# Kernel optimization log

Measured on AMD Instinct MI355X. Metric: run time of the kernel, lower is better.

## Reference

```python
"""Hybrid causal decoder trunk, DEPTH layers over all SEQ positions.

Even layers: one combined input projection whose columns feed two parallel mixers,
  A = chunked causal gMLP spatial gating (4 channel groups x 128, chunks of 128 positions)
  B = RWKV-7 time mixing (8 heads x 64, data-dependent decay, vector-valued delta-rule state)
  outputs concatenated -> one output projection.
Odd layers: C = dilated sliding-window attention (16 heads x 64, NoPE), every head uses the
  three (window, dilation) patterns (128,1), (512,4), (2048,16) with keys gathered by stride,
  the three partial attentions combined weighted by their softmax denominators.
Every layer: pre-RMSNorm mixer + residual, then pre-RMSNorm gated FFN with causal depthwise
conv (width 3) between up-projection and activation + residual. Final RMSNorm.
Input x: (BATCH, SEQ, D_MODEL) float32. Output: (BATCH, SEQ, D_MODEL).
"""
import jax, jax.numpy as jnp
from jax import lax
import numpy as np

D_MODEL = 1024
BATCH = 1
SEQ = 16384
DEPTH = 2

N_EVEN = (DEPTH + 1) // 2
N_ODD = DEPTH // 2

A_WIDTH = D_MODEL // 2
A_GROUP = 128
A_GROUPS = A_WIDTH // A_GROUP
A_CHUNK = 128
LN_EPS = 1e-5
B_WIDTH = D_MODEL // 2
B_HEAD = 64
B_HEADS = B_WIDTH // B_HEAD
LORA_W = 64
LORA_A = 64
LORA_G = 128
GN_EPS = 64e-5
SHIFT_W = 3 * B_WIDTH + LORA_W + LORA_A + LORA_G
EVEN_IN = 2 * A_WIDTH + SHIFT_W
C_HEAD = 64
C_HEADS = D_MODEL // C_HEAD
C_PATTERNS = ((128, 1), (512, 4), (2048, 16))
Q_BLOCK = 128
NEG_INF = -1e30
D_FF = 2816
CONV_WIDTH = 3
RMS_EPS = 1e-6


def rmsnorm(x, g):
    xf = x.astype(jnp.float32)
    y = xf * lax.rsqrt(jnp.mean(xf * xf, axis=-1, keepdims=True) + RMS_EPS)
    return (y * g.astype(jnp.float32)).astype(x.dtype)


def shift_prev(h):
    return jnp.pad(h, ((0, 0), (1, 0), (0, 0)))[:, :-1]


def chunked_spatial_gating(u, v, ln_g, ln_b, w_s, b_s):
    bsz, t_len, _ = v.shape
    vf = v.astype(jnp.float32)
    mean = jnp.mean(vf, axis=-1, keepdims=True)
    var = jnp.mean(jnp.square(vf - mean), axis=-1, keepdims=True)
    vn = (vf - mean) * lax.rsqrt(var + LN_EPS) * ln_g.astype(jnp.float32) + ln_b.astype(jnp.float32)
    vc = vn.reshape(bsz, t_len // A_CHUNK, A_CHUNK, A_GROUPS, A_GROUP)
    causal = jnp.tril(jnp.ones((A_CHUNK, A_CHUNK), jnp.float32))
    mixed = jnp.einsum('gts,bnsgc->bntgc', w_s.astype(jnp.float32) * causal, vc)
    mixed = mixed + b_s.astype(jnp.float32).T[None, None, :, :, None]
    return u * mixed.reshape(bsz, t_len, A_WIDTH).astype(u.dtype)


def rwkv7_time_mix(p, mu, w0, w2, a0, a2, g2, k_k, k_a, r_k, gn_g, gn_b):
    bsz, t_len, _ = p.shape
    p = p + (shift_prev(p) - p) * mu
    cuts = np.cumsum([B_WIDTH, B_WIDTH, B_WIDTH, LORA_W, LORA_A])
    r, k, v, lw, la, lg = jnp.split(p, [int(c) for c in cuts], axis=-1)
    w = -jax.nn.softplus(-(w0 + jnp.tanh(lw) @ w2)) - 0.5
    decay = jnp.exp(-jnp.exp(w.astype(jnp.float32)))
    a = jax.nn.sigmoid(a0 + la @ a2)
    g = jax.nn.sigmoid(lg) @ g2

    def heads(z):
        return z.reshape(bsz, t_len, B_HEADS, B_HEAD).astype(jnp.float32)

    kk = heads(k * k_k)
    kk = kk * lax.rsqrt(jnp.maximum(jnp.sum(kk * kk, -1, keepdims=True), 1e-24))
    k = k * (1.0 + (a - 1.0) * k_a)
    rh, kh, vh, ah, wh = heads(r), heads(k), heads(v), heads(a), decay.reshape(bsz, t_len, B_HEADS, B_HEAD)

    def step(S, inp):
        r_t, w_t, k_t, v_t, kk_t, a_t = inp
        sa = jnp.einsum('bhvk,bhk->bhv', S, -kk_t)
        S = (S * w_t[:, :, None, :] + sa[..., None] * (kk_t * a_t)[:, :, None, :]
             + v_t[..., None] * k_t[:, :, None, :])
        return S, jnp.einsum('bhvk,bhk->bhv', S, r_t)

    tm = lambda z: jnp.swapaxes(z, 0, 1)
    S0 = jnp.zeros((bsz, B_HEADS, B_HEAD, B_HEAD), jnp.float32)
    _, o = lax.scan(step, S0, (tm(rh), tm(wh), tm(kh), tm(vh), tm(kk), tm(ah)))
    o = tm(o)
    mean = jnp.mean(o, -1, keepdims=True)
    var = jnp.mean(jnp.square(o - mean), -1, keepdims=True)
    o = ((o - mean) * lax.rsqrt(var + GN_EPS) * gn_g.reshape(B_HEADS, B_HEAD).astype(jnp.float32)
         + gn_b.reshape(B_HEADS, B_HEAD).astype(jnp.float32))
    bonus = jnp.sum(rh * kh * r_k.astype(jnp.float32), -1, keepdims=True) * vh
    out = (o + bonus).reshape(bsz, t_len, B_WIDTH).astype(p.dtype)
    return out * g


def dilated_attention(q, k, v):
    bsz, t_len = q.shape[:2]
    qf = q.astype(jnp.float32) * (C_HEAD ** -0.5)
    kf = k.astype(jnp.float32)
    vf = v.astype(jnp.float32)

    def block(t0):
        qb = lax.dynamic_slice_in_dim(qf, t0, Q_BLOCK, axis=1)
        i = t0 + jnp.arange(Q_BLOCK)
        outs, lses = [], []
        for window, dil in C_PATTERNS:
            j = jnp.arange(window // dil + 1)
            pos = i[:, None] - dil * j[None, :]
            valid = pos >= 0
            idx = jnp.maximum(pos, 0)
            kg = jnp.take(kf, idx, axis=1)
            vg = jnp.take(vf, idx, axis=1)
            s = jnp.einsum('bihd,bijhd->bhij', qb, kg)
            s = jnp.where(valid[None, None], s, NEG_INF)
            lse = jax.nn.logsumexp(s, axis=-1)
            pr = jnp.exp(s - lse[..., None])
            outs.append(jnp.einsum('bhij,bijhd->bihd', pr, vg))
            lses.append(lse)
        wts = jax.nn.softmax(jnp.stack(lses), axis=0)
        wts = jnp.transpose(wts, (0, 1, 3, 2))[..., None]
        return jnp.sum(wts * jnp.stack(outs), axis=0)

    starts = jnp.arange(t_len // Q_BLOCK) * Q_BLOCK
    ob = lax.map(block, starts)
    out = jnp.swapaxes(ob, 0, 1).reshape(bsz, t_len, C_HEADS * C_HEAD)
    return out.astype(q.dtype)


def conv_glu_ffn(h, w_up, conv_w, conv_b, w_down):
    z = h @ w_up
    z1 = shift_prev(z)
    z2 = shift_prev(z1)
    z = conv_w[0] * z2 + conv_w[1] * z1 + conv_w[2] * z + conv_b
    gate, val = jnp.split(z, 2, axis=-1)
    return (jax.nn.silu(gate) * val) @ w_down


def setup_inputs(seed: int = 0) -> dict:
    key = jax.random.key(seed)
    cnt = [0]

    def nk():
        cnt[0] += 1
        return jax.random.fold_in(key, cnt[0])

    def nrm(shape, scale):
        return scale * jax.random.normal(nk(), shape, jnp.float32)

    def gain(shape):
        return 1.0 + 0.02 * jax.random.normal(nk(), shape, jnp.float32)

    def unif(shape, lo, hi):
        return jax.random.uniform(nk(), shape, jnp.float32, lo, hi)

    D, E, O = D_MODEL, N_EVEN, N_ODD
    return {
        "x": nrm((BATCH, SEQ, D), 1.0),
        "ev_norm": gain((E, D)),
        "ev_w_in": nrm((E, D, EVEN_IN), D ** -0.5),
        "ev_ln_g": gain((E, A_WIDTH)),
        "ev_ln_b": nrm((E, A_WIDTH), 0.02),
        "ev_w_s": nrm((E, A_GROUPS, A_CHUNK, A_CHUNK), A_CHUNK ** -0.5),
        "ev_b_s": gain((E, A_GROUPS, A_CHUNK)),
        "ev_mu": unif((E, SHIFT_W), 0.0, 1.0),
        "ev_w0": unif((E, B_WIDTH), -6.5, -1.5),
        "ev_w2": nrm((E, LORA_W, B_WIDTH), 0.5 * LORA_W ** -0.5),
        "ev_a0": nrm((E, B_WIDTH), 0.1),
        "ev_a2": nrm((E, LORA_A, B_WIDTH), 0.5 * LORA_A ** -0.5),
        "ev_g2": nrm((E, LORA_G, B_WIDTH), LORA_G ** -0.5),
        "ev_k_k": 0.85 + nrm((E, B_WIDTH), 0.02),
        "ev_k_a": gain((E, B_WIDTH)),
        "ev_r_k": nrm((E, B_HEADS, B_HEAD), 0.1),
        "ev_gn_g": gain((E, B_WIDTH)),
        "ev_gn_b": nrm((E, B_WIDTH), 0.02),
        "ev_w_out": nrm((E, D, D), D ** -0.5),
        "od_norm": gain((O, D)),
        "od_w_qkv": nrm((O, D, 3 * D), D ** -0.5),
        "od_w_out": nrm((O, D, D), D ** -0.5),
        "ff_norm": gain((DEPTH, D)),
        "ff_w_up": nrm((DEPTH, D, 2 * D_FF), D ** -0.5),
        "ff_conv_w": nrm((DEPTH, CONV_WIDTH, 2 * D_FF), CONV_WIDTH ** -0.5),
        "ff_conv_b": nrm((DEPTH, 2 * D_FF), 0.02),
        "ff_w_down": nrm((DEPTH, D_FF, D), D_FF ** -0.5),
        "final_norm": gain((D,)),
    }


def reference(x, ev_norm, ev_w_in, ev_ln_g, ev_ln_b, ev_w_s, ev_b_s, ev_mu, ev_w0, ev_w2,
              ev_a0, ev_a2, ev_g2, ev_k_k, ev_k_a, ev_r_k, ev_gn_g, ev_gn_b, ev_w_out,
              od_norm, od_w_qkv, od_w_out, ff_norm, ff_w_up, ff_conv_w, ff_conv_b, ff_w_down,
              final_norm):
    bsz, t_len, _ = x.shape
    for layer in range(DEPTH):
        j = layer // 2
        if layer % 2 == 0:
            h = rmsnorm(x, ev_norm[j])
            p = h @ ev_w_in[j]
            y_a = chunked_spatial_gating(p[..., :A_WIDTH], p[..., A_WIDTH:2 * A_WIDTH],
                                         ev_ln_g[j], ev_ln_b[j], ev_w_s[j], ev_b_s[j])
            y_b = rwkv7_time_mix(p[..., 2 * A_WIDTH:], ev_mu[j], ev_w0[j], ev_w2[j], ev_a0[j],
                                 ev_a2[j], ev_g2[j], ev_k_k[j], ev_k_a[j], ev_r_k[j],
                                 ev_gn_g[j], ev_gn_b[j])
            x = x + jnp.concatenate([y_a, y_b], axis=-1) @ ev_w_out[j]
        else:
            h = rmsnorm(x, od_norm[j])
            qkv = (h @ od_w_qkv[j]).reshape(bsz, t_len, 3, C_HEADS, C_HEAD)
            y = dilated_attention(qkv[:, :, 0], qkv[:, :, 1], qkv[:, :, 2])
            x = x + y @ od_w_out[j]
        x = x + conv_glu_ffn(rmsnorm(x, ff_norm[layer]), ff_w_up[layer], ff_conv_w[layer],
                             ff_conv_b[layer], ff_w_down[layer])
    return rmsnorm(x, final_norm)
```

## Files before the change

### kernel.hip

```cpp
#include <hip/hip_runtime.h>
#include <hip/hip_cooperative_groups.h>
#include <cstdio>
#include <cstdint>
namespace cg = cooperative_groups;
namespace pg8 {
#define PG8_LAS __attribute__((address_space(3)))
typedef unsigned short bf16_t;
typedef short bf16x8 __attribute__((ext_vector_type(8)));
typedef float f32x4 __attribute__((ext_vector_type(4)));
typedef unsigned u32x4 __attribute__((ext_vector_type(4)));
constexpr int BM = 256, BK = 64, HALF = 128, HTB = HALF * BK * 2  , STAGE_BYTES = 8 * HTB, NXCD = 8, WGM = 8;

__host__ __device__ __forceinline__ int lds_byte(int r, int c) { const int st = (r >> 4) * 2 + (c >> 5), rr = r & 15, cc = c & 31, ob = rr * 64 + cc * 2; return st * 1024 + (ob ^ (((ob >> 9) & 1) << 5)); }
__host__ __device__ __forceinline__ void stage_rc(int b, int& R, int& C) { const int st = b / 1024, sb = b % 1024, swz = sb ^ (((sb >> 9) & 1) << 5); R = (st >> 1) * 16 + swz / 64; C = (st & 1) * 32 + (swz % 64) / 2; }
__host__ __device__ __forceinline__ int perm32(int rho) { const int n = rho >> 4, i = rho & 15; return 8 * (i >> 2) + 4 * n + (i & 3); }

struct Unit { int pm, pn; };
struct Gemm { const bf16_t* A; const bf16_t* Bt; int M, N, K; long tA, hA, tB, hB; int remapA; };

struct StaticOrder {
    int nM, nN, nwg, G, c;
    __host__ __device__ void init(int M, int N, int G_, int c_) { nM = M / BM; nN = N / BM; nwg = nM * nN; G = G_; c = c_; }
    __host__ __device__ void init2(int nM_, int nN_, int G_, int c_) { nM = nM_; nN = nN_; nwg = nM * nN; G = G_; c = c_; }
    __host__ __device__ bool next(int i, Unit& u) const {
// ... 355 lines not shown
        for (int ct = 0; ct < 8; ++ct) { const bf16x8 bfr = *(const LAS bf16x8*)(Vt + (16 * ct + r) * 136 + ks * 32 + q4 * 8); acc[ct] = MFMA16(af, bfr, acc[ct]); }
    }
#pragma unroll
    for (int ct = 0; ct < 8; ++ct)
#pragma unroll
        for (int e = 0; e < 4; ++e) {
            const int t = 16 * wave + 4 * q4 + e, c = 16 * ct + r;
            const float mixed = acc[ct][e] + b_s[g * 128 + t];
            const float u = bf2f(P[(size_t)(t0 + t) * EIN + g * 128 + c]);
            Y[(size_t)(t0 + t) * D + g * 128 + c] = (bf16)f2bf(u * mixed);
        }
    __syncthreads();
}

struct RwkvW { const float *mu, *w0, *a0, *k_k, *k_a, *r_k; const bf16 *w2t, *a2t, *g2t; };
__device__ __forceinline__ float shifted(const bf16* P, int t, int col, float mu) {
    const float cur = bf2f(P[(size_t)t * EIN + col]); const float prev = t > 0 ? bf2f(P[(size_t)(t - 1) * EIN + col]) : 0.f; return cur + (prev - cur) * mu;
}
__device__ __forceinline__ void rwkv_prep_item(LAS unsigned char* lds, int item, int tid, int wave, int lane, const bf16* P, const RwkvW& W,
                                               float* LD, bf16* KK, bf16* BB, bf16* KP, bf16* RR, bf16* VV, bf16* GG, float* BS) {
    const int t0 = item * 64;
    LAS bf16* Xl = (LAS bf16*)lds;
    for (int idx = tid; idx < 64 * 256; idx += 512) {
        const int t = idx >> 8, j = idx & 255;
        const float ps = shifted(P, t0 + t, 1024 + 1536 + j, W.mu[1536 + j]);
        const float val = j < 64 ? tanhf(ps) : (j < 128 ? ps : 1.0f / (1.0f + __expf(-ps)));
        Xl[t * 264 + j] = (bf16)f2bf(val);
    }
    __syncthreads();
    const int h = wave, r = lane & 15, q4 = lane >> 4;
    for (int tt = 0; tt < 4; ++tt) {
        f32x4 aW[4], aA[4], aG[4];
#pragma unroll
        for (int ct = 0; ct < 4; ++ct) { aW[ct] = (f32x4){0.f, 0.f, 0.f, 0.f}; aA[ct] = aW[ct]; aG[ct] = aW[ct]; }
#pragma unroll
        for (int ks = 0; ks < 2; ++ks) {
            const bf16x8 xw = *(const LAS bf16x8*)(Xl + (16 * tt + r) * 264 + ks * 32 + q4 * 8);
            const bf16x8 xa = *(const LAS bf16x8*)(Xl + (16 * tt + r) * 264 + 64 + ks * 32 + q4 * 8);
#pragma unroll
            for (int ct = 0; ct < 4; ++ct) {
                const bf16x8 yw = *(const bf16x8*)(W.w2t + (size_t)(h * 64 + 16 * ct + r) * 64 + ks * 32 + q4 * 8);
                const bf16x8 ya = *(const bf16x8*)(W.a2t + (size_t)(h * 64 + 16 * ct + r) * 64 + ks * 32 + q4 * 8);
                aW[ct] = MFMA16(xw, yw, aW[ct]); aA[ct] = MFMA16(xa, ya, aA[ct]);
            }
        }
#pragma unroll
        for (int ks = 0; ks < 4; ++ks) {
            const bf16x8 xg = *(const LAS bf16x8*)(Xl + (16 * tt + r) * 264 + 128 + ks * 32 + q4 * 8);
#pragma unroll
            for (int ct = 0; ct < 4; ++ct) {
                const bf16x8 yg = *(const bf16x8*)(W.g2t + (size_t)(h * 64 + 16 * ct + r) * 128 + ks * 32 + q4 * 8);
                aG[ct] = MFMA16(xg, yg, aG[ct]);
            }
        }
#pragma unroll
        for (int e = 0; e < 4; ++e) {
            const int t = t0 + 16 * tt + 4 * q4 + e;
            float kkr[4], av[4]; float ss = 0.f, bon = 0.f;
#pragma unroll
            for (int ct = 0; ct < 4; ++ct) {
                const int c = h * 64 + 16 * ct + r;
                const float r_ = shifted(P, t, 1024 + c, W.mu[c]);
                const float k_ = shifted(P, t, 1024 + 512 + c, W.mu[512 + c]);
                const float v_ = shifted(P, t, 1024 + 1024 + c, W.mu[1024 + c]);
                const float xw = -(W.w0[c] + aW[ct][e]);
                const float sp = xw > 20.f ? xw : log1pf(__expf(xw));
                const float wv = -sp - 0.5f;
                const float ld = -__expf(wv);
                const float a = 1.0f / (1.0f + __expf(-(W.a0[c] + aA[ct][e])));
                const float kr = k_ * W.k_k[c];
                const float kp = k_ * (1.0f + (a - 1.0f) * W.k_a[c]);
                kkr[ct] = kr; av[ct] = a; ss += kr * kr; bon += r_ * kp * W.r_k[c];
                const size_t o = (size_t)t * BW + c;
                LD[o] = ld; KP[o] = (bf16)f2bf(kp); RR[o] = (bf16)f2bf(r_); VV[o] = (bf16)f2bf(v_); GG[o] = (bf16)f2bf(aG[ct][e]);
            }
#pragma unroll
            for (int o = 1; o < 16; o <<= 1) { ss += __shfl_xor(ss, o); bon += __shfl_xor(bon, o); }
            const float inv = 1.0f / sqrtf(fmaxf(ss, 1e-24f));
#pragma unroll
            for (int ct = 0; ct < 4; ++ct) {
                const int c = h * 64 + 16 * ct + r; const size_t o = (size_t)t * BW + c;
                const float kk = kkr[ct] * inv;
                KK[o] = (bf16)f2bf(kk); BB[o] = (bf16)f2bf(kk * av[ct]);
            }
            if (r == 0) BS[(size_t)t * 8 + h] = bon;
        }
    }
    __syncthreads();
}

struct ScanRegs { unsigned short kk[8], bb[8], kp[8], rr[8], vv[8]; float ld[8]; };
__device__ __forceinline__ void scan_load(ScanRegs& R, int t0, int hc, int hv, const float* LD, const bf16* KK, const bf16* BB, const bf16* KP, const bf16* RR, const bf16* VV) {
#pragma unroll
    for (int i = 0; i < 8; ++i) { const size_t o = (size_t)(t0 + i) * BW;
        R.kk[i] = KK[o + hc]; R.bb[i] = BB[o + hc]; R.kp[i] = KP[o + hc]; R.rr[i] = RR[o + hc]; R.ld[i] = LD[o + hc]; R.vv[i] = VV[o + hv]; }
}
__device__ __forceinline__ void rwkv_scan_wave(int gwv, int lane, const float* LD, const bf16* KK, const bf16* BB, const bf16* KP, const bf16* RR, const bf16* VV, float* OSC) {
    const int h = gwv >> 6, v = gwv & 63, hc = h * 64 + lane, hv = h * 64 + v;
    float S = 0.f;
    ScanRegs cur, nxt;
    scan_load(cur, 0, hc, hv, LD, KK, BB, KP, RR, VV);
    for (int t0 = 0; t0 < M; t0 += 8) {
        const int tn = (t0 + 8 < M) ? t0 + 8 : t0;
        scan_load(nxt, tn, hc, hv, LD, KK, BB, KP, RR, VV);
#pragma unroll
        for (int i = 0; i < 8; ++i) {
            const float kk = bf2f(cur.kk[i]), bb = bf2f(cur.bb[i]), kp = bf2f(cur.kp[i]), rr = bf2f(cur.rr[i]), vv = bf2f(cur.vv[i]);
            const float dec = __expf(cur.ld[i]);
            const float sa = wave_sum_uniform(S * kk);
            S = S * dec - sa * bb + vv * kp;
            const float o = wave_sum_uniform(S * rr);
            if (lane == 0) OSC[(size_t)(t0 + i) * BW + hv] = o;
        }
        cur = nxt;
    }
}
__device__ __forceinline__ void rwkv_out_row(int t, int lane, const float* OSC, const float* BS, const bf16* VV, const bf16* GG, const float* gn_g, const float* gn_b, bf16* Y) {
    const int c0 = lane * 8;
    const f32x4 o0 = *(const f32x4*)(OSC + (size_t)t * BW + c0), o1 = *(const f32x4*)(OSC + (size_t)t * BW + c0 + 4);
    float v[8] = {o0.x, o0.y, o0.z, o0.w, o1.x, o1.y, o1.z, o1.w};
    float s = 0.f;
#pragma unroll
    for (int e = 0; e < 8; ++e) s += v[e];
    s += __shfl_xor(s, 1); s += __shfl_xor(s, 2); s += __shfl_xor(s, 4);
    const float mean = s * (1.f / 64.f);
    float q = 0.f;
#pragma unroll
    for (int e = 0; e < 8; ++e) { v[e] -= mean; q += v[e] * v[e]; }
    q += __shfl_xor(q, 1); q += __shfl_xor(q, 2); q += __shfl_xor(q, 4);
    const float rstd = 1.0f / sqrtf(q * (1.f / 64.f) + 64e-5f);
    const float bon = BS[(size_t)t * 8 + (lane >> 3)];
    const v4u vraw = *(const v4u*)(VV + (size_t)t * BW + c0), graw = *(const v4u*)(GG + (size_t)t * BW + c0);
    const unsigned vr[4] = {vraw.x, vraw.y, vraw.z, vraw.w}, gr[4] = {graw.x, graw.y, graw.z, graw.w};
    float outv[8];
#pragma unroll
    for (int e = 0; e < 8; ++e) {
        const float vv = (e & 1) ? __uint_as_float(vr[e >> 1] & 0xffff0000u) : __uint_as_float(vr[e >> 1] << 16);
        const float gg = (e & 1) ? __uint_as_float(gr[e >> 1] & 0xffff0000u) : __uint_as_float(gr[e >> 1] << 16);
        outv[e] = (v[e] * rstd * gn_g[c0 + e] + gn_b[c0 + e] + bon * vv) * gg;
    }
    v4u w; w.x = pk2(outv[0], outv[1]); w.y = pk2(outv[2], outv[3]); w.z = pk2(outv[4], outv[5]); w.w = pk2(outv[6], outv[7]);
    *(v4u*)(Y + (size_t)t * D + 512 + c0) = w;
}

__device__ __forceinline__ void vtrans_item(LAS unsigned char* lds, int item, int tid, const bf16* QKV, bf16* VT1, bf16* VT4, bf16* VT16) {
    const int h = item >> 6, blk = item & 63, t0 = blk * 256;
    LAS bf16* Vl = (LAS bf16*)lds;
#pragma unroll
    for (int i = 0; i < 4; ++i) { const int idx = tid + 512 * i, t = idx >> 3, ch = idx & 7;
        *(LAS v4u*)(Vl + t * 72 + ch * 8) = *(const v4u*)(QKV + (size_t)(t0 + t) * NQKV + 2048 + h * 64 + ch * 8); }
    __syncthreads();
#pragma unroll
    for (int i = 0; i < 4; ++i) {
        const int idx = tid + 512 * i, d = idx >> 5;
        { const int j = idx & 31; unsigned short e[8];
#pragma unroll
          for (int k = 0; k < 8; ++k) e[k] = Vl[(8 * j + k) * 72 + d];
          v4u o; o.x = e[0] | ((unsigned)e[1] << 16); o.y = e[2] | ((unsigned)e[3] << 16); o.z = e[4] | ((unsigned)e[5] << 16); o.w = e[6] | ((unsigned)e[7] << 16);
          *(v4u*)(VT1 + (size_t)(h * 64 + d) * 16384 + t0 + 8 * j) = o; }
        { const int c4 = (idx >> 3) & 3, j = idx & 7; unsigned short e[8];
#pragma unroll
          for (int k = 0; k < 8; ++k) e[k] = Vl[(4 * (8 * j + k) + c4) * 72 + d];
          v4u o; o.x = e[0] | ((unsigned)e[1] << 16); o.y = e[2] | ((unsigned)e[3] << 16); o.z = e[4] | ((unsigned)e[5] << 16); o.w = e[6] | ((unsigned)e[7] << 16);
          *(v4u*)(VT4 + ((size_t)(h * 64 + d) * 4 + c4) * 4096 + t0 / 4 + 8 * j) = o; }
        { const int c16 = (idx >> 1) & 15, j = idx & 1; unsigned short e[8];
#pragma unroll
          for (int k = 0; k < 8; ++k) e[k] = Vl[(16 * (8 * j + k) + c16) * 72 + d];
          v4u o; o.x = e[0] | ((unsigned)e[1] << 16); o.y = e[2] | ((unsigned)e[3] << 16); o.z = e[4] | ((unsigned)e[5] << 16); o.w = e[6] | ((unsigned)e[7] << 16);
          *(v4u*)(VT16 + ((size_t)(h * 64 + d) * 16 + c16) * 1024 + t0 / 16 + 8 * j) = o; }
    }
    __syncthreads();
}

struct AttnFrags { bf16x8 ka0, ka1, kb0, kb1, vf[4]; };
template <int DIL>
__device__ __forceinline__ void attn_load(AttnFrags& f, const bf16* Kb, const bf16* VT, int h, int cp, int nb, int kA, int r, int q4) {
    constexpr int TD = M / DIL;
    int posA = cp + DIL * (nb + kA), posB = posA + 4 * DIL;
    posA = posA < 0 ? 0 : (posA > M - 1 ? M - 1 : posA); posB = posB < 0 ? 0 : (posB > M - 1 ? M - 1 : posB);
    f.ka0 = *(const bf16x8*)(Kb + (size_t)posA * NQKV); f.ka1 = *(const bf16x8*)(Kb + (size_t)posA * NQKV + 32);
    f.kb0 = *(const bf16x8*)(Kb + (size_t)posB * NQKV); f.kb1 = *(const bf16x8*)(Kb + (size_t)posB * NQKV + 32);
    int nv = nb + 8 * q4; nv = nv < 0 ? 0 : (nv > TD - 8 ? TD - 8 : nv);
#pragma unroll
    for (int dt = 0; dt < 4; ++dt) f.vf[dt] = *(const bf16x8*)(VT + ((size_t)(h * 64 + 16 * dt + r) * DIL + cp) * TD + nv);
}
__device__ __forceinline__ void attn_group(const AttnFrags& f, int nb, int nlo, int nhi, int q4, const bf16x8 (&qf)[2], f32x4 (&o)[4], float& lrun) {
    const float C = 0.125f * 1.4426950408889634f;
    f32x4 sA = (f32x4){0.f, 0.f, 0.f, 0.f}, sB = sA;
    sA = MFMA16(f.ka0, qf[0], sA); sA = MFMA16(f.ka1, qf[1], sA);
    sB = MFMA16(f.kb0, qf[0], sB); sB = MFMA16(f.kb1, qf[1], sB);
    float p[8]; float ps = 0.f;
    const int n0 = nb + 8 * q4;
#pragma unroll
    for (int e = 0; e < 8; ++e) {
        const int n = n0 + e;
        const float ex = __builtin_amdgcn_exp2f(fminf((e < 4 ? sA[e & 3] : sB[e & 3]) * C, 100.f));
        p[e] = (n >= nlo && n <= nhi) ? ex : 0.f; ps += p[e];
    }
    lrun += ps;
    v4u pw; pw.x = pk2(p[0], p[1]); pw.y = pk2(p[2], p[3]); pw.z = pk2(p[4], p[5]); pw.w = pk2(p[6], p[7]);
    const bf16x8 pf = __builtin_bit_cast(bf16x8, pw);
#pragma unroll
    for (int dt = 0; dt < 4; ++dt) o[dt] = MFMA16(f.vf[dt], pf, o[dt]);
}
template <int DIL, int NGRP>
__device__ __forceinline__ void attn_pattern(const bf16* QKV, const bf16* VT, int h, int blk, int cls, int lane, const bf16x8 (&qf)[2], f32x4 (&o)[4], float& lrun) {
    const int r = lane & 15, q4 = lane >> 4, m = r;
    const int cp = cls & (DIL - 1);
    const int nq = (256 * blk + cls - cp) / DIL + (16 / DIL) * m;
    const int nstart = (256 * blk) / DIL - 128;
    const int nlo = nq - 128 < 0 ? 0 : nq - 128, nhi = nq;
    const int kA = 8 * (r >> 2) + (r & 3);
    const bf16* Kb = QKV + 1024 + h * 64 + q4 * 8;
    AttnFrags fa, fb;
    attn_load<DIL>(fa, Kb, VT, h, cp, nstart, kA, r, q4);
#pragma unroll 1
    for (int g = 0; g < NGRP; g += 2) {
        if (g + 1 < NGRP) attn_load<DIL>(fb, Kb, VT, h, cp, nstart + 32 * (g + 1), kA, r, q4);
        attn_group(fa, nstart + 32 * g, nlo, nhi, q4, qf, o, lrun);
        if (g + 1 < NGRP) {
            if (g + 2 < NGRP) attn_load<DIL>(fa, Kb, VT, h, cp, nstart + 32 * (g + 2), kA, r, q4);
            attn_group(fb, nstart + 32 * (g + 1), nlo, nhi, q4, qf, o, lrun);
        }
    }
}
__device__ __forceinline__ void attn_wave_item(const bf16* QKV, const bf16* VT1, const bf16* VT4, const bf16* VT16, bf16* AO, int h, int blk, int cls, int lane) {
    const int r = lane & 15, q4 = lane >> 4;
    const int im = 256 * blk + cls + 16 * r;
    bf16x8 qf[2];
    qf[0] = *(const bf16x8*)(QKV + (size_t)im * NQKV + h * 64 + q4 * 8);
    qf[1] = *(const bf16x8*)(QKV + (size_t)im * NQKV + h * 64 + 32 + q4 * 8);
    f32x4 o[4];
#pragma unroll
    for (int dt = 0; dt < 4; ++dt) o[dt] = (f32x4){0.f, 0.f, 0.f, 0.f};
    float lrun = 0.f;
    attn_pattern<1, 12>(QKV, VT1, h, blk, cls, lane, qf, o, lrun);
    attn_pattern<4, 6>(QKV, VT4, h, blk, cls, lane, qf, o, lrun);
    attn_pattern<16, 5>(QKV, VT16, h, blk, cls, lane, qf, o, lrun);
    float l = lrun; l += __shfl_xor(l, 16); l += __shfl_xor(l, 32);
    const float inv = 1.0f / l;
#pragma unroll
    for (int dt = 0; dt < 4; ++dt) {
        v2u w; w.x = pk2(o[dt][0] * inv, o[dt][1] * inv); w.y = pk2(o[dt][2] * inv, o[dt][3] * inv);
        *(v2u*)(AO + (size_t)im * D + h * 64 + 16 * dt + 4 * q4) = w;
    }
}
constexpr int CH_CL = 0, CH_AT = 17408, CH_RT = CH_AT + 9216, CH_BT = CH_RT + 9216, CH_KT = CH_BT + 9216, CH_BHT = CH_KT + 9216, CH_KHT = CH_BHT + 9216, CH_VT = CH_KHT + 9216,
              CH_MABF = CH_VT + 9216, CH_MAK = CH_MABF + 17408, CH_MBR = CH_MAK + 9216, CH_MKR = CH_MBR + 9216, CH_GL = CH_MKR + 9216, CH_MABB = CH_GL + 256, CH_TJ = CH_MABB + 9216, CH_END = CH_TJ + 2048;
static_assert(CH_END <= 147456, "chunk LDS map");
__device__ __forceinline__ void unpack8(const v4u raw, float (&v)[8]) {
    v[0] = __uint_as_float(raw.x << 16); v[1] = __uint_as_float(raw.x & 0xffff0000u); v[2] = __uint_as_float(raw.y << 16); v[3] = __uint_as_float(raw.y & 0xffff0000u);
    v[4] = __uint_as_float(raw.z << 16); v[5] = __uint_as_float(raw.z & 0xffff0000u); v[6] = __uint_as_float(raw.w << 16); v[7] = __uint_as_float(raw.w & 0xffff0000u);
}
__device__ __forceinline__ v4u pack8(const float (&v)[8]) { v4u o; o.x = pk2(v[0], v[1]); o.y = pk2(v[2], v[3]); o.z = pk2(v[4], v[5]); o.w = pk2(v[6], v[7]); return o; }

__device__ __forceinline__ void rwkv_chunk_item(LAS unsigned char* lds, int item, int tid, int wave, int lane, const bf16* P, const RwkvW& W, bf16* VV, bf16* GG, float* BS,
                                                bf16* PMT, float* SLOC, bf16* QT, float* OLT) {
    const int c = item >> 3, h = item & 7, t0 = c * 64;
    LAS float* CL = (LAS float*)(lds + CH_CL); LAS float* Y5F = (LAS float*)(lds + CH_CL);
    LAS bf16* AT = (LAS bf16*)(lds + CH_AT); LAS bf16* RT = (LAS bf16*)(lds + CH_RT); LAS bf16* BT = (LAS bf16*)(lds + CH_BT); LAS bf16* KT = (LAS bf16*)(lds + CH_KT);
    LAS bf16* UB = BT; LAS bf16* WB = KT;
    LAS bf16* BHT = (LAS bf16*)(lds + CH_BHT); LAS bf16* KHT = (LAS bf16*)(lds + CH_KHT); LAS bf16* VT = (LAS bf16*)(lds + CH_VT);
    LAS float* MABF = (LAS float*)(lds + CH_MABF); LAS bf16* MAK = (LAS bf16*)(lds + CH_MAK); LAS bf16* MBR = (LAS bf16*)(lds + CH_MBR); LAS bf16* MKR = (LAS bf16*)(lds + CH_MKR);
    LAS float* GL = (LAS float*)(lds + CH_GL); LAS bf16* MABB = (LAS bf16*)(lds + CH_MABB); LAS bf16* TJB = (LAS bf16*)(lds + CH_TJ);
    LAS bf16* Xl = (LAS bf16*)(lds + CH_MABF);
    LAS float* LDv = (LAS float*)(lds + CH_AT);
    LAS float* SSP = (LAS float*)(lds + CH_TJ);
    const int r = lane & 15, q4 = lane >> 4, par = wave & 1;
    for (int idx = tid; idx < 64 * 256; idx += 512) {
        const int t = idx >> 8, j = idx & 255;
        const float ps = shifted(P, t0 + t, 1024 + 1536 + j, W.mu[1536 + j]);
        const float val = j < 64 ? tanhf(ps) : (j < 128 ? ps : 1.0f / (1.0f + __expf(-ps)));
        Xl[t * 264 + j] = (bf16)f2bf(val);
    }
    __syncthreads();
    const int tt = wave >> 1;
    float kr_[2][4], a_[2][4], kp_[2][4], r_s[2][4], v_s[2][4];
    {
        f32x4 aW[2], aA[2], aG[2];
#pragma unroll
        for (int ci = 0; ci < 2; ++ci) { aW[ci] = (f32x4){0.f, 0.f, 0.f, 0.f}; aA[ci] = aW[ci]; aG[ci] = aW[ci]; }
#pragma unroll
        for (int ks = 0; ks < 2; ++ks) {
            const bf16x8 xw = *(const LAS bf16x8*)(Xl + (16 * tt + r) * 264 + ks * 32 + q4 * 8);
            const bf16x8 xa = *(const LAS bf16x8*)(Xl + (16 * tt + r) * 264 + 64 + ks * 32 + q4 * 8);
#pragma unroll
            for (int ci = 0; ci < 2; ++ci) {
                const int crow = h * 64 + 16 * (2 * par + ci) + r;
                const bf16x8 yw = *(const bf16x8*)(W.w2t + (size_t)crow * 64 + ks * 32 + q4 * 8);
                const bf16x8 ya = *(const bf16x8*)(W.a2t + (size_t)crow * 64 + ks * 32 + q4 * 8);
                aW[ci] = MFMA16(xw, yw, aW[ci]); aA[ci] = MFMA16(xa, ya, aA[ci]);
            }
        }
#pragma unroll
        for (int ks = 0; ks < 4; ++ks) {
            const bf16x8 xg = *(const LAS bf16x8*)(Xl + (16 * tt + r) * 264 + 128 + ks * 32 + q4 * 8);
#pragma unroll
            for (int ci = 0; ci < 2; ++ci) {
                const bf16x8 yg = *(const bf16x8*)(W.g2t + (size_t)(h * 64 + 16 * (2 * par + ci) + r) * 128 + ks * 32 + q4 * 8);
                aG[ci] = MFMA16(xg, yg, aG[ci]);
            }
        }
#pragma unroll
        for (int e = 0; e < 4; ++e) {
            const int tl = 16 * tt + 4 * q4 + e, t = t0 + tl;
            float ss = 0.f, bon = 0.f;
#pragma unroll
            for (int ci = 0; ci < 2; ++ci) {
                const int cl_ = 16 * (2 * par + ci) + r, cc = h * 64 + cl_;
                const float rv = shifted(P, t, 1024 + cc, W.mu[cc]);
                const float kv = shifted(P, t, 1024 + 512 + cc, W.mu[512 + cc]);
                const float vv = shifted(P, t, 1024 + 1024 + cc, W.mu[1024 + cc]);
                const float xw = -(W.w0[cc] + aW[ci][e]);
                const float sp = xw > 20.f ? xw : log1pf(__expf(xw));
                const float ld = -__expf(-sp - 0.5f);
                const float a = 1.0f / (1.0f + __expf(-(W.a0[cc] + aA[ci][e])));
                const float kr = kv * W.k_k[cc];
                const float kp = kv * (1.0f + (a - 1.0f) * W.k_a[cc]);
                kr_[ci][e] = kr; a_[ci][e] = a; kp_[ci][e] = bf2f((bf16)f2bf(kp)); r_s[ci][e] = bf2f((bf16)f2bf(rv)); v_s[ci][e] = vv;
                ss += kr * kr; bon += rv * kp * W.r_k[cc];
                LDv[tl * 64 + cl_] = ld;
                const size_t o = (size_t)t * BW + cc;
                VV[o] = (bf16)f2bf(vv); GG[o] = (bf16)f2bf(aG[ci][e]);
            }
#pragma unroll
            for (int o = 1; o < 16; o <<= 1) { ss += __shfl_xor(ss, o); bon += __shfl_xor(bon, o); }
            if (r == 0) { SSP[tl * 2 + par] = ss; SSP[128 + tl * 2 + par] = bon; }
        }
    }
    __syncthreads();
    if (tid < 64) {
        float run = 0.f;
#pragma unroll 16
        for (int t = 0; t < 64; ++t) { run += LDv[t * 64 + tid]; CL[t * 64 + tid] = run; }
        GL[tid] = __expf(run);
    } else if (tid < 128) {
        const int tl = tid - 64;
        BS[(size_t)(t0 + tl) * 8 + h] = SSP[128 + tl * 2] + SSP[128 + tl * 2 + 1];
    }
    __syncthreads();
    {
#pragma unroll
        for (int ci = 0; ci < 2; ++ci) {
            const int k = 16 * (2 * par + ci) + r;
            const float clL = CL[63 * 64 + k];
            float bh[4], kh[4], vq[4];
#pragma unroll
            for (int e = 0; e < 4; ++e) {
                const int tl = 16 * tt + 4 * q4 + e;
                const float inv = 1.0f / sqrtf(fmaxf(SSP[tl * 2] + SSP[tl * 2 + 1], 1e-24f));
                const float kk = bf2f((bf16)f2bf(kr_[ci][e] * inv));
                const float bb = bf2f((bf16)f2bf(kk * a_[ci][e]));
                const float cl = CL[tl * 64 + k], clp = tl > 0 ? CL[(tl - 1) * 64 + k] : 0.f;
                const float en = __expf(-cl), eh = __expf(clL - cl);
                AT[tl * 72 + k] = (bf16)f2bf(-kk * __expf(clp)); RT[tl * 72 + k] = (bf16)f2bf(r_s[ci][e] * __expf(cl));
                BT[tl * 72 + k] = (bf16)f2bf(bb * en); KT[tl * 72 + k] = (bf16)f2bf(kp_[ci][e] * en);
                bh[e] = bb * eh; kh[e] = kp_[ci][e] * eh; vq[e] = v_s[ci][e];
            }
            const int tb = 16 * tt + 4 * q4;
            v2u w; w.x = pk2(bh[0], bh[1]); w.y = pk2(bh[2], bh[3]); *(LAS v2u*)(BHT + k * 72 + tb) = w;
            w.x = pk2(kh[0], kh[1]); w.y = pk2(kh[2], kh[3]); *(LAS v2u*)(KHT + k * 72 + tb) = w;
            w.x = pk2(vq[0], vq[1]); w.y = pk2(vq[2], vq[3]); *(LAS v2u*)(VT + k * 72 + tb) = w;
        }
    }
    __syncthreads();
    {
        const int mi = wave >> 1;
        const LAS bf16* X = (mi == 0 || mi == 2) ? BT : KT; const LAS bf16* Y = (mi < 2) ? AT : RT;
        f32x4 acc[2][4];
#pragma unroll
        for (int a = 0; a < 2; ++a)
#pragma unroll
            for (int b = 0; b < 4; ++b) acc[a][b] = (f32x4){0.f, 0.f, 0.f, 0.f};
#pragma unroll
        for (int ks = 0; ks < 2; ++ks) {
            bf16x8 xf[2], yf[4];
#pragma unroll
            for (int a = 0; a < 2; ++a) xf[a] = *(const LAS bf16x8*)(X + (16 * (2 * par + a) + r) * 72 + ks * 32 + q4 * 8);
#pragma unroll
            for (int b = 0; b < 4; ++b) yf[b] = *(const LAS bf16x8*)(Y + (16 * b + r) * 72 + ks * 32 + q4 * 8);
#pragma unroll
            for (int a = 0; a < 2; ++a)
#pragma unroll
                for (int b = 0; b < 4; ++b) acc[a][b] = MFMA16(xf[a], yf[b], acc[a][b]);
        }
#pragma unroll
        for (int a = 0; a < 2; ++a)
#pragma unroll
            for (int b = 0; b < 4; ++b) {
                const int s0 = 16 * (2 * par + a) + 4 * q4, t = 16 * b + r;
                f32x4 m;
#pragma unroll
                for (int e = 0; e < 4; ++e) m[e] = ((mi < 2) ? (s0 + e < t) : (s0 + e <= t)) ? acc[a][b][e] : 0.f;
                if (mi == 0) { *(LAS f32x4*)(MABF + t * 68 + s0) = m; v2u w; w.x = pk2(m[0], m[1]); w.y = pk2(m[2], m[3]); *(LAS v2u*)(MABB + t * 72 + s0) = w; }
                else { LAS bf16* Mo = (mi == 1) ? MAK : (mi == 2 ? MBR : MKR); v2u w; w.x = pk2(m[0], m[1]); w.y = pk2(m[2], m[3]); *(LAS v2u*)(Mo + t * 72 + s0) = w; }
            }
    }
    __syncthreads();
// ... 265 lines not shown
        __builtin_amdgcn_s_sleep(1);
        if ((++sp & 255u) == 0u) { if (xb_ld(&bar[XB_TMO])) break; if (sp > XB_SPIN_CAP) { atomicAdd(&bar[XB_TMO], 1u); break; } }
    }
    nloc = mine > 0u ? mine : 1u; nx = cnt > 0u ? cnt : 1u;
}

__device__ __forceinline__ void xcd_barrier(const XcdBarrier& b) {
    asm volatile("s_waitcnt vmcnt(0)" ::: "memory");
    __syncthreads();
    if (threadIdx.x == 0) {
        unsigned* bar = b.bar;
        __builtin_amdgcn_s_waitcnt(0);
        unsigned nloc = b.st[0], nx = b.st[1];
        if (nloc == 0u) { xcd_barrier_complete(bar, b.x, nloc, nx); b.st[0] = nloc; b.st[1] = nx; }
        const unsigned old = xb_add(&bar[XB_XSUB(b.x)], 1u);
        const unsigned gen = old / nloc;
        if (old + 1u == (gen + 1u) * nloc) {
            __builtin_amdgcn_fence(__ATOMIC_RELEASE, "agent");
            asm volatile("s_waitcnt vmcnt(0)" ::: "memory");
            const unsigned og = xb_add(&bar[XB_TOP], 1u);
            const unsigned tg = og / nx;
            if (og + 1u == (tg + 1u) * nx) xb_add(&bar[XB_TOPGEN], 1u);
            else XB_SPIN(xb_ld(&bar[XB_TOPGEN]) == tg, bar);
            __builtin_amdgcn_fence(__ATOMIC_ACQUIRE, "agent");
            xb_add(&bar[XB_XGEN(b.x)], 1u);
            asm volatile("s_waitcnt vmcnt(0)" ::: "memory");
        } else {
            XB_SPIN(xb_ld(&bar[XB_XGEN(b.x)]) == gen, bar);
            __builtin_amdgcn_fence(__ATOMIC_ACQUIRE, "agent");
            asm volatile("s_waitcnt vmcnt(0)" ::: "memory");
        }
    }
    __syncthreads();
}
struct Args { const float* in[28]; float* out; unsigned char* ws; };
#define GRID_SYNC() xcd_barrier(xbar)
#define PHASE_VARS int tid = threadIdx.x; asm volatile("" : "+v"(tid)); const int lane = tid & 63; const int wave = __builtin_amdgcn_readfirstlane(tid >> 6); \
    int G = gridDim.x; asm volatile("" : "+s"(G)); int bx = blockIdx.x; asm volatile("" : "+s"(bx)); const int gw = bx * NWAVES + wave, NGW = G * NWAVES; (void)lane; (void)gw; (void)NGW; (void)tid
#define WSP(T, off) ((T*)(args.ws + (off)))
#define XIN (args.in[0])
#define OUTF (args.out)
#define WA WSP(bf16, WS_WA)
#define WB WSP(bf16, WS_WB)
#define XN WSP(bf16, WS_XN)
#define P WSP(bf16, WS_P)
#define LD WSP(float, WS_LD)
#define KK WSP(bf16, WS_KK)
#define BB WSP(bf16, WS_BB)
#define KP WSP(bf16, WS_KP)
#define RR WSP(bf16, WS_RR)
#define VV WSP(bf16, WS_VV)
#define GG ((bf16*)args.out)
#define SCB ((bf16*)((unsigned char*)args.out + 16 * MiB))
#define OLT ((float*)((unsigned char*)args.out + 32 * MiB))
#define PMT WSP(bf16, WS_LD)
#define SLOC WSP(float, WS_LD + 16 * MiB)
#define QTB WSP(bf16, WS_LD + 48 * MiB)
#define BS WSP(float, WS_BS)
#define W2T WSP(bf16, WS_W2T)
#define A2T WSP(bf16, WS_A2T)
#define G2T WSP(bf16, WS_G2T)
#define YC WSP(bf16, WS_XN)
#define ACT WSP(bf16, WS_GEN)
#define QKV WSP(bf16, WS_QKV)
#define VT1 WSP(bf16, WS_VT1)
#define VT4 WSP(bf16, WS_VT4)
#define VT16 WSP(bf16, WS_VT16)
__global__ void __launch_bounds__(NWAVES * 64, 2) hybrid_fwd(Args args) {
    extern __shared__ __attribute__((aligned(16))) unsigned char lds_raw[];
    LAS unsigned char* lds = (LAS unsigned char*)lds_raw;
    if (threadIdx.x < 16) ((LAS unsigned*)(lds + LDS_BYTES - 64))[threadIdx.x] = 0u;
    __syncthreads();
    const XcdBarrier xbar = xcd_barrier_post((unsigned*)args.ws, (volatile LAS unsigned*)(lds + LDS_BYTES - 64));

    { PHASE_VARS;
    {
        LAS float* scr = (LAS float*)(lds + wave * 16384);
        const int IL = 16 + 16 + 32;
        for (int it = gw; it < IL; it += NGW) {
            if (it < 16) transpose_item(args.in[9], 64, 512, W2T, scr, it, lane);
            else if (it < 32) transpose_item(args.in[11], 64, 512, A2T, scr, it - 16, lane);
            else transpose_item(args.in[12], 128, 512, G2T, scr, it - 32, lane);
        }
        norm_phase(lds, gw, NGW, wave, lane, XIN, args.in[1], XN, args.in[2], D, EIN, WA, args.in[18], D, D, WB);
    }

    }
    cg::this_grid().sync();
    { PHASE_VARS;

    {
        pg8::Gemm g{XN, WA, M, EIN, D, 256L * D * 2, 128L * D * 2, 256L * D * 2, 128L * D * 2, 0}; pg8::StaticOrder S; S.init(M, EIN, G, bx);
        pg8::EpiBf16<0> E{P, EIN, nullptr, 0, 0, 1.f};
        pg8::gemm_phase<pg8::EpiBf16<0>, pg8::StaticOrder, true, true>(lds, g, S, E);
    }

    }
    GRID_SYNC();
    { PHASE_VARS;
        RwkvW W{args.in[7], args.in[8], args.in[10], args.in[13], args.in[14], args.in[15], W2T, A2T, G2T};
        for (int it = bx; it < (M / 64) * 8; it += G) rwkv_chunk_item(lds, it, tid, wave, lane, P, W, VV, GG, BS, PMT, SLOC, QTB, OLT);
    }
    GRID_SYNC();
    { PHASE_VARS;
        if (bx < 32) rwkv_state_scan_wg(lds, bx, tid, wave, lane, PMT, SLOC, SCB);
        else for (int it = bx - 32; it < (M / 128) * 4; it += G - 32) gmlp_item(lds, it, tid, wave, lane, P, args.in[3], args.in[4], args.in[5], args.in[6], YC);
    }
    GRID_SYNC();
    { PHASE_VARS;
        for (int it = gw; it < (M / 64) * 8; it += NGW) rwkv_chunk_out(it, lane, SCB, QTB, OLT, BS, VV, GG, args.in[16], args.in[17], YC);
    }
    GRID_SYNC();
    { PHASE_VARS;

    {
        pg8::Gemm g{YC, WB, M, D, D, 256L * D * 2, 128L * D * 2, 256L * D * 2, 128L * D * 2, 0}; pg8::StaticOrder S; S.init(M, D, G, bx);
        pg8::EpiRes E{XIN, OUTF, D};
        pg8::gemm_phase<pg8::EpiRes, pg8::StaticOrder, true, true>(lds, g, S, E);
    }

    }
    GRID_SYNC();
    { PHASE_VARS;
        norm_phase(lds, gw, NGW, wave, lane, OUTF, args.in[22] + 0 * D, XN, args.in[23] + (size_t)0 * D * FF2, D, FF2, WA, args.in[26] + (size_t)0 * FF * D, FF, D, WB);
    }
    GRID_SYNC();
    { PHASE_VARS;
        pg8::Gemm g{XN - 2 * D, WA, M, FF2, D, 248L * D * 2, 124L * D * 2, 128L * D * 2, 2816L * D * 2, 1}; pg8::StaticOrder S; S.init2(67, 22, G, bx);
        pg8::EpiConvGlu E{ACT, args.in[24] + (size_t)0 * 3 * FF2, args.in[25] + (size_t)0 * FF2, M};
        pg8::gemm_phase<pg8::EpiConvGlu, pg8::StaticOrder, true, true>(lds, g, S, E);
    }
    GRID_SYNC();
    { PHASE_VARS;
        pg8::Gemm g{ACT, WB, M, D, FF, 256L * FF * 2, 128L * FF * 2, 256L * FF * 2, 128L * FF * 2, 0}; pg8::StaticOrder S; S.init(M, D, G, bx);
        pg8::EpiRes E{OUTF, OUTF, D};
        pg8::gemm_phase<pg8::EpiRes, pg8::StaticOrder, true, true>(lds, g, S, E);
    }
    GRID_SYNC();
    { PHASE_VARS;
        norm_phase(lds, gw, NGW, wave, lane, OUTF, args.in[19], XN, args.in[20], D, NQKV, WA, args.in[21], D, D, WB);
    }
    GRID_SYNC();
    { PHASE_VARS;
        pg8::Gemm g{XN, WA, M, NQKV, D, 256L * D * 2, 128L * D * 2, 256L * D * 2, 128L * D * 2, 0}; pg8::StaticOrder S; S.init(M, NQKV, G, bx);
        pg8::EpiBf16<0> E{QKV, NQKV, nullptr, 0, 0, 1.f};
        pg8::gemm_phase<pg8::EpiBf16<0>, pg8::StaticOrder, true, true>(lds, g, S, E);
    }
    GRID_SYNC();
    { PHASE_VARS;
        for (int it = bx; it < 16 * 64; it += G) vtrans_item(lds, it, tid, QKV, VT1, VT4, VT16);
    }
    GRID_SYNC();
    { PHASE_VARS;
        for (int it = bx; it < 16 * 64; it += G) {
            const int h = it >> 6, blk = it & 63;
            attn_wave_item(QKV, VT1, VT4, VT16, YC, h, blk, 2 * wave, lane);
            attn_wave_item(QKV, VT1, VT4, VT16, YC, h, blk, 2 * wave + 1, lane);
        }
    }
    GRID_SYNC();
    { PHASE_VARS;
        pg8::Gemm g{YC, WB, M, D, D, 256L * D * 2, 128L * D * 2, 256L * D * 2, 128L * D * 2, 0}; pg8::StaticOrder S; S.init(M, D, G, bx);
        pg8::EpiRes E{OUTF, OUTF, D};
        pg8::gemm_phase<pg8::EpiRes, pg8::StaticOrder, true, true>(lds, g, S, E);
    }
    GRID_SYNC();
    { PHASE_VARS;
        norm_phase(lds, gw, NGW, wave, lane, OUTF, args.in[22] + 1 * D, XN, args.in[23] + (size_t)1 * D * FF2, D, FF2, WA, args.in[26] + (size_t)1 * FF * D, FF, D, WB);
    }
    GRID_SYNC();
    { PHASE_VARS;
        pg8::Gemm g{XN - 2 * D, WA, M, FF2, D, 248L * D * 2, 124L * D * 2, 128L * D * 2, 2816L * D * 2, 1}; pg8::StaticOrder S; S.init2(67, 22, G, bx);
        pg8::EpiConvGlu E{ACT, args.in[24] + (size_t)1 * 3 * FF2, args.in[25] + (size_t)1 * FF2, M};
        pg8::gemm_phase<pg8::EpiConvGlu, pg8::StaticOrder, true, true>(lds, g, S, E);
    }
    GRID_SYNC();
    { PHASE_VARS;
        pg8::Gemm g{ACT, WB, M, D, FF, 256L * FF * 2, 128L * FF * 2, 256L * FF * 2, 128L * FF * 2, 0}; pg8::StaticOrder S; S.init(M, D, G, bx);
        pg8::EpiRes E{OUTF, OUTF, D};
        pg8::gemm_phase<pg8::EpiRes, pg8::StaticOrder, true, true>(lds, g, S, E);
    }
    GRID_SYNC();
    { PHASE_VARS;
        for (int m = gw; m < M; m += NGW) rms_row_inplace(OUTF + (size_t)m * D, args.in[27], lane);
    }
}

#undef WSP
#undef XIN
#undef OUTF
#undef WA
#undef WB
#undef XN
#undef P
#undef LD
#undef KK
#undef BB
#undef KP
#undef RR
#undef VV
#undef GG
#undef SCB
#undef OLT
#undef PMT
#undef SLOC
#undef QTB
#undef BS
#undef W2T
#undef A2T
#undef G2T
#undef YC
#undef ACT
#undef QKV
#undef VT1
#undef VT4
#undef VT16
extern "C" void kernel_launch(void* const* d_in, const int* in_sizes, int n_in, void* d_out, int out_size, void* d_ws, size_t ws_size, hipStream_t stream) {
    static int grid = 0;
    if (grid == 0) {
        if (n_in != 28 || in_sizes[0] != M * D || out_size != M * D || ws_size < WS_END) { fprintf(stderr, "kernel_launch: unexpected shapes (n_in %d, in0 %d, out %d, ws %zu)\n", n_in, n_in > 0 ? in_sizes[0] : -1, out_size, ws_size); grid = -1; return; }
        int dev = 0, cus = 0, per_cu = 0;
        if (hipGetDevice(&dev) != hipSuccess || hipDeviceGetAttribute(&cus, hipDeviceAttributeMultiprocessorCount, dev) != hipSuccess) { grid = -1; return; }
        if (hipFuncSetAttribute((const void*)hybrid_fwd, hipFuncAttributeMaxDynamicSharedMemorySize, LDS_BYTES) != hipSuccess) { fprintf(stderr, "kernel_launch: hipFuncSetAttribute failed\n"); grid = -1; return; }
        if (hipOccupancyMaxActiveBlocksPerMultiprocessor(&per_cu, (const void*)hybrid_fwd, NWAVES * 64, LDS_BYTES) != hipSuccess || per_cu < 1) { fprintf(stderr, "kernel_launch: occupancy query says %d\n", per_cu); per_cu = 1; }
        (void)hipGetLastError();
        grid = cus;
    }
    if (grid < 0) return;
    if (hipMemsetAsync(d_ws, 0, 65536, stream) != hipSuccess) { fprintf(stderr, "kernel_launch: hipMemsetAsync failed\n"); return; }
    Args a{};
    for (int i = 0; i < 28; ++i) a.in[i] = (const float*)d_in[i];
    a.out = (float*)d_out; a.ws = (unsigned char*)d_ws;
    void* kargs[] = {&a};
    hipError_t e = hipLaunchCooperativeKernel((const void*)hybrid_fwd, dim3(grid), dim3(NWAVES * 64), kargs, LDS_BYTES, stream);
    if (e != hipSuccess) fprintf(stderr, "kernel_launch: cooperative launch failed: %s (grid %d)\n", hipGetErrorString(e), grid);
}
```

Before: 1.998 ms.

## Restructure dilated attention into contiguous query tiles with LDS accumulation

```diff
diff --git a/kernel.hip b/kernel.hip
--- a/kernel.hip
+++ b/kernel.hip
@@ -531,37 +531,38 @@
     __syncthreads();
 #pragma unroll
     for (int i = 0; i < 4; ++i) {
-        const int idx = tid + 512 * i, d = idx >> 5;
-        { const int j = idx & 31; unsigned short e[8];
-#pragma unroll
-          for (int k = 0; k < 8; ++k) e[k] = Vl[(8 * j + k) * 72 + d];
+        const int idx = tid + 512 * i, half = idx & 1, dd = (idx >> 1) & 63;
+        { const int nbl = idx >> 7; unsigned short e[8];
+#pragma unroll
+          for (int k = 0; k < 8; ++k) e[k] = Vl[(16 * nbl + 8 * half + k) * 72 + dd];
           v4u o; o.x = e[0] | ((unsigned)e[1] << 16); o.y = e[2] | ((unsigned)e[3] << 16); o.z = e[4] | ((unsigned)e[5] << 16); o.w = e[6] | ((unsigned)e[7] << 16);
-          *(v4u*)(VT1 + (size_t)(h * 64 + d) * 16384 + t0 + 8 * j) = o; }
-        { const int c4 = (idx >> 3) & 3, j = idx & 7; unsigned short e[8];
-#pragma unroll
-          for (int k = 0; k < 8; ++k) e[k] = Vl[(4 * (8 * j + k) + c4) * 72 + d];
+          *(v4u*)(VT1 + ((((size_t)h * 1024 + 16 * blk + nbl) * 64 + dd) * 16 + 8 * half)) = o; }
+        { const int nbl = (idx >> 7) & 3, c4 = idx >> 9; unsigned short e[8];
+#pragma unroll
+          for (int k = 0; k < 8; ++k) e[k] = Vl[(4 * (16 * nbl + 8 * half + k) + c4) * 72 + dd];
           v4u o; o.x = e[0] | ((unsigned)e[1] << 16); o.y = e[2] | ((unsigned)e[3] << 16); o.z = e[4] | ((unsigned)e[5] << 16); o.w = e[6] | ((unsigned)e[7] << 16);
-          *(v4u*)(VT4 + ((size_t)(h * 64 + d) * 4 + c4) * 4096 + t0 / 4 + 8 * j) = o; }
-        { const int c16 = (idx >> 1) & 15, j = idx & 1; unsigned short e[8];
-#pragma unroll
-          for (int k = 0; k < 8; ++k) e[k] = Vl[(16 * (8 * j + k) + c16) * 72 + d];
+          *(v4u*)(VT4 + (((((size_t)h * 4 + c4) * 256 + 4 * blk + nbl) * 64 + dd) * 16 + 8 * half)) = o; }
+        { const int c16 = idx >> 7; unsigned short e[8];
+#pragma unroll
+          for (int k = 0; k < 8; ++k) e[k] = Vl[(16 * (8 * half + k) + c16) * 72 + dd];
           v4u o; o.x = e[0] | ((unsigned)e[1] << 16); o.y = e[2] | ((unsigned)e[3] << 16); o.z = e[4] | ((unsigned)e[5] << 16); o.w = e[6] | ((unsigned)e[7] << 16);
-          *(v4u*)(VT16 + ((size_t)(h * 64 + d) * 16 + c16) * 1024 + t0 / 16 + 8 * j) = o; }
+          *(v4u*)(VT16 + (((((size_t)h * 16 + c16) * 64 + blk) * 64 + dd) * 16 + 8 * half)) = o; }
     }
     __syncthreads();
 }
 
 struct AttnFrags { bf16x8 ka0, ka1, kb0, kb1, vf[4]; };
 template <int DIL>
-__device__ __forceinline__ void attn_load(AttnFrags& f, const bf16* Kb, const bf16* VT, int h, int cp, int nb, int kA, int r, int q4) {
-    constexpr int TD = M / DIL;
+__device__ __forceinline__ void attn_load(AttnFrags& f, const bf16* Kb, const bf16* VTc, int cp, int nb, int kA, int r, int q4) {
+    constexpr int NB16 = M / DIL / 16;
     int posA = cp + DIL * (nb + kA), posB = posA + 4 * DIL;
     posA = posA < 0 ? 0 : (posA > M - 1 ? M - 1 : posA); posB = posB < 0 ? 0 : (posB > M - 1 ? M - 1 : posB);
     f.ka0 = *(const bf16x8*)(Kb + (size_t)posA * NQKV); f.ka1 = *(const bf16x8*)(Kb + (size_t)posA * NQKV + 32);
     f.kb0 = *(const bf16x8*)(Kb + (size_t)posB * NQKV); f.kb1 = *(const bf16x8*)(Kb + (size_t)posB * NQKV + 32);
-    int nv = nb + 8 * q4; nv = nv < 0 ? 0 : (nv > TD - 8 ? TD - 8 : nv);
-#pragma unroll
-    for (int dt = 0; dt < 4; ++dt) f.vf[dt] = *(const bf16x8*)(VT + ((size_t)(h * 64 + 16 * dt + r) * DIL + cp) * TD + nv);
+    int bi = (nb >> 4) + (q4 >> 1); bi = bi < 0 ? 0 : (bi > NB16 - 1 ? NB16 - 1 : bi);
+    const bf16* vp = VTc + ((size_t)bi * 64 + r) * 16 + 8 * (q4 & 1);
+#pragma unroll
+    for (int dt = 0; dt < 4; ++dt) f.vf[dt] = *(const bf16x8*)(vp + dt * 256);
 }
 __device__ __forceinline__ void attn_group(const AttnFrags& f, int nb, int nlo, int nhi, int q4, const bf16x8 (&qf)[2], f32x4 (&o)[4], float& lrun) {
     const float C = 0.125f * 1.4426950408889634f;
@@ -582,47 +583,64 @@
 #pragma unroll
     for (int dt = 0; dt < 4; ++dt) o[dt] = MFMA16(f.vf[dt], pf, o[dt]);
 }
-template <int DIL, int NGRP>
-__device__ __forceinline__ void attn_pattern(const bf16* QKV, const bf16* VT, int h, int blk, int cls, int lane, const bf16x8 (&qf)[2], f32x4 (&o)[4], float& lrun) {
-    const int r = lane & 15, q4 = lane >> 4, m = r;
-    const int cp = cls & (DIL - 1);
-    const int nq = (256 * blk + cls - cp) / DIL + (16 / DIL) * m;
-    const int nstart = (256 * blk) / DIL - 128;
-    const int nlo = nq - 128 < 0 ? 0 : nq - 128, nhi = nq;
+template <int DIL, bool FIRST>
+__device__ __forceinline__ void attn_tile(LAS float* OACC, LAS float* LACC, const bf16* QKV, const bf16* VT, int h, int blk, int cp, int nq0, int qloc0, int qstep, int lane) {
+    constexpr int NB16 = M / DIL / 16;
+    const int r = lane & 15, q4 = lane >> 4;
+    const int qloc = qloc0 + qstep * r, pos = 256 * blk + qloc;
+    bf16x8 qf[2];
+    qf[0] = *(const bf16x8*)(QKV + (size_t)pos * NQKV + h * 64 + q4 * 8);
+    qf[1] = *(const bf16x8*)(QKV + (size_t)pos * NQKV + h * 64 + 32 + q4 * 8);
+    const int nq = nq0 + r, nlo = nq - 128 < 0 ? 0 : nq - 128, nhi = nq, ns = nq0 - 128;
     const int kA = 8 * (r >> 2) + (r & 3);
     const bf16* Kb = QKV + 1024 + h * 64 + q4 * 8;
-    AttnFrags fa, fb;
-    attn_load<DIL>(fa, Kb, VT, h, cp, nstart, kA, r, q4);
-#pragma unroll 1
-    for (int g = 0; g < NGRP; g += 2) {
-        if (g + 1 < NGRP) attn_load<DIL>(fb, Kb, VT, h, cp, nstart + 32 * (g + 1), kA, r, q4);
-        attn_group(fa, nstart + 32 * g, nlo, nhi, q4, qf, o, lrun);
-        if (g + 1 < NGRP) {
-            if (g + 2 < NGRP) attn_load<DIL>(fa, Kb, VT, h, cp, nstart + 32 * (g + 2), kA, r, q4);
-            attn_group(fb, nstart + 32 * (g + 1), nlo, nhi, q4, qf, o, lrun);
-        }
-    }
-}
-__device__ __forceinline__ void attn_wave_item(const bf16* QKV, const bf16* VT1, const bf16* VT4, const bf16* VT16, bf16* AO, int h, int blk, int cls, int lane) {
-    const int r = lane & 15, q4 = lane >> 4;
-    const int im = 256 * blk + cls + 16 * r;
-    bf16x8 qf[2];
-    qf[0] = *(const bf16x8*)(QKV + (size_t)im * NQKV + h * 64 + q4 * 8);
-    qf[1] = *(const bf16x8*)(QKV + (size_t)im * NQKV + h * 64 + 32 + q4 * 8);
+    const bf16* VTc = VT + (size_t)(h * DIL + cp) * NB16 * 1024;
     f32x4 o[4];
 #pragma unroll
     for (int dt = 0; dt < 4; ++dt) o[dt] = (f32x4){0.f, 0.f, 0.f, 0.f};
     float lrun = 0.f;
-    attn_pattern<1, 12>(QKV, VT1, h, blk, cls, lane, qf, o, lrun);
-    attn_pattern<4, 6>(QKV, VT4, h, blk, cls, lane, qf, o, lrun);
-    attn_pattern<16, 5>(QKV, VT16, h, blk, cls, lane, qf, o, lrun);
-    float l = lrun; l += __shfl_xor(l, 16); l += __shfl_xor(l, 32);
-    const float inv = 1.0f / l;
+    AttnFrags fa, fb;
+    attn_load<DIL>(fa, Kb, VTc, cp, ns, kA, r, q4);
+    attn_load<DIL>(fb, Kb, VTc, cp, ns + 32, kA, r, q4);
+    attn_group(fa, ns, nlo, nhi, q4, qf, o, lrun);
+    attn_load<DIL>(fa, Kb, VTc, cp, ns + 64, kA, r, q4);
+    attn_group(fb, ns + 32, nlo, nhi, q4, qf, o, lrun);
+    attn_load<DIL>(fb, Kb, VTc, cp, ns + 96, kA, r, q4);
+    attn_group(fa, ns + 64, nlo, nhi, q4, qf, o, lrun);
+    attn_load<DIL>(fa, Kb, VTc, cp, ns + 128, kA, r, q4);
+    attn_group(fb, ns + 96, nlo, nhi, q4, qf, o, lrun);
+    attn_group(fa, ns + 128, nlo, nhi, q4, qf, o, lrun);
+    lrun += __shfl_xor(lrun, 16); lrun += __shfl_xor(lrun, 32);
+    LAS float* orow = OACC + qloc * 68 + 4 * q4;
 #pragma unroll
     for (int dt = 0; dt < 4; ++dt) {
-        v2u w; w.x = pk2(o[dt][0] * inv, o[dt][1] * inv); w.y = pk2(o[dt][2] * inv, o[dt][3] * inv);
-        *(v2u*)(AO + (size_t)im * D + h * 64 + 16 * dt + 4 * q4) = w;
-    }
+        if (FIRST) *(LAS f32x4*)(orow + 16 * dt) = o[dt];
+        else { const f32x4 prev = *(const LAS f32x4*)(orow + 16 * dt); *(LAS f32x4*)(orow + 16 * dt) = prev + o[dt]; }
+    }
+    if (q4 == 0) { if (FIRST) LACC[qloc] = lrun; else LACC[qloc] += lrun; }
+}
+__device__ __forceinline__ void attn_item(LAS unsigned char* lds, int item, int tid, int wave, int lane, const bf16* QKV, const bf16* VT1, const bf16* VT4, const bf16* VT16, bf16* AO) {
+    const int h = item >> 6, blk = item & 63;
+    LAS float* OACC = (LAS float*)lds;
+    LAS float* LACC = (LAS float*)(lds + 256 * 68 * 4);
+#pragma unroll 1
+    for (int a = 0; a < 2; ++a) { const int ti = 2 * wave + a; attn_tile<1, true>(OACC, LACC, QKV, VT1, h, blk, 0, 256 * blk + 16 * ti, 16 * ti, 1, lane); }
+    __syncthreads();
+#pragma unroll 1
+    for (int a = 0; a < 2; ++a) { const int ti = 2 * wave + a, c4 = ti >> 2, jj = ti & 3; attn_tile<4, false>(OACC, LACC, QKV, VT4, h, blk, c4, 64 * blk + 16 * jj, c4 + 64 * jj, 4, lane); }
+    __syncthreads();
+#pragma unroll 1
+    for (int a = 0; a < 2; ++a) { const int ti = 2 * wave + a; attn_tile<16, false>(OACC, LACC, QKV, VT16, h, blk, ti, 16 * blk, ti, 16, lane); }
+    __syncthreads();
+#pragma unroll
+    for (int i = 0; i < 4; ++i) {
+        const int idx = tid + 512 * i, q = idx >> 3, j = idx & 7;
+        const float inv = 1.0f / LACC[q];
+        const f32x4 a0 = *(const LAS f32x4*)(OACC + q * 68 + 8 * j), a1 = *(const LAS f32x4*)(OACC + q * 68 + 8 * j + 4);
+        v4u w; w.x = pk2(a0[0] * inv, a0[1] * inv); w.y = pk2(a0[2] * inv, a0[3] * inv); w.z = pk2(a1[0] * inv, a1[1] * inv); w.w = pk2(a1[2] * inv, a1[3] * inv);
+        *(v4u*)(AO + (size_t)(256 * blk + q) * D + h * 64 + 8 * j) = w;
+    }
+    __syncthreads();
 }
 constexpr int CH_CL = 0, CH_AT = 17408, CH_RT = CH_AT + 9216, CH_BT = CH_RT + 9216, CH_KT = CH_BT + 9216, CH_BHT = CH_KT + 9216, CH_KHT = CH_BHT + 9216, CH_VT = CH_KHT + 9216,
               CH_MABF = CH_VT + 9216, CH_MAK = CH_MABF + 17408, CH_MBR = CH_MAK + 9216, CH_MKR = CH_MBR + 9216, CH_GL = CH_MKR + 9216, CH_MABB = CH_GL + 256, CH_TJ = CH_MABB + 9216, CH_END = CH_TJ + 2048;
@@ -1194,11 +1212,7 @@
     }
     GRID_SYNC();
     { PHASE_VARS;
-        for (int it = bx; it < 16 * 64; it += G) {
-            const int h = it >> 6, blk = it & 63;
-            attn_wave_item(QKV, VT1, VT4, VT16, YC, h, blk, 2 * wave, lane);
-            attn_wave_item(QKV, VT1, VT4, VT16, YC, h, blk, 2 * wave + 1, lane);
-        }
+        for (int it = bx; it < 16 * 64; it += G) attn_item(lds, it, tid, wave, lane, QKV, VT1, VT4, VT16, YC);
     }
     GRID_SYNC();
     { PHASE_VARS;
```

Result: faster. 1.818 ms (-9.0%).
